# Kernel optimization log

Measured on AMD Instinct MI355X. Metric: run time of the kernel, lower is better.

## Reference

```python
import jax, jax.numpy as jnp
from jax import lax

D_MODEL = 1024
BATCH = 4
SEQ = 4096
DEPTH = 2

MEM_LEN = 256
D_MIX = D_MODEL
HEAD_DIM = 64
SG_WIDTH = D_MIX // 2
SG_GROUPS = SG_WIDTH // HEAD_DIM
SG_CHUNK = 128
NSA_WIDTH = D_MIX - SG_WIDTH
NSA_HEADS = NSA_WIDTH // HEAD_DIM
NSA_KV_HEADS = 2
NSA_GROUP = NSA_HEADS // NSA_KV_HEADS
KV_WIDTH = NSA_KV_HEADS * HEAD_DIM
N_BRANCH = 3
CMP_BLOCK = 32
CMP_STRIDE = 16
CMP_HIDDEN = 256
SLC_BLOCK = 64
SLC_TOPK = 16
WINDOW = 512
Q_BLOCK = 128
FORCE_SCORE = 1e4
IN_COLS = 2 * SG_WIDTH + NSA_WIDTH + 6 * KV_WIDTH + NSA_HEADS * N_BRANCH
MEM_HEADS = 4
MEM_HEAD_DIM = 128
D_FF = 4 * D_MODEL
EPS = 1e-6


def rms_norm(x, g):
    xf = x.astype(jnp.float32)
    y = xf * lax.rsqrt(jnp.mean(xf * xf, axis=-1, keepdims=True) + EPS)
    return (y * g.astype(jnp.float32)).astype(x.dtype)


def layer_norm(x, g, b):
    xf = x.astype(jnp.float32)
    mu = jnp.mean(xf, axis=-1, keepdims=True)
    xc = xf - mu
    y = xc * lax.rsqrt(jnp.mean(xc * xc, axis=-1, keepdims=True) + EPS)
    return (y * g.astype(jnp.float32) + b.astype(jnp.float32)).astype(x.dtype)


def masked_softmax(s, mask):
    s = jnp.where(mask, s.astype(jnp.float32), -jnp.inf)
    m = jnp.max(s, axis=-1, keepdims=True)
    m = jnp.where(jnp.isfinite(m), m, 0.0)
    e = jnp.exp(s - m)
    d = jnp.sum(e, axis=-1, keepdims=True)
    return e / jnp.where(d > 0, d, 1.0)


def spatial_gating_unit(u, v, ln_g, ln_b, w_s, b_s):
    B, T, _ = u.shape
    v = layer_norm(v, ln_g, ln_b)
    vb = v.reshape(B, T // SG_CHUNK, SG_CHUNK, SG_GROUPS, HEAD_DIM)
    causal = jnp.tril(jnp.ones((SG_CHUNK, SG_CHUNK), dtype=bool))
    w = jnp.where(causal[None], w_s, 0)
    s = jnp.einsum('gts,bcsgd->bctgd', w, vb) + b_s.T[None, None, :, :, None]
    return u * s.reshape(B, T, SG_WIDTH)


def compress_blocks(k, pos, w1, b1, w2, b2):
    B, T, H, d = k.shape
    kc = k.reshape(B, T // CMP_STRIDE, CMP_STRIDE, H, d)
    blocks = jnp.concatenate([kc[:, :-1], kc[:, 1:]], axis=2) + pos[None, None, :, None, :]
    flat = blocks.transpose(0, 1, 3, 2, 4).reshape(B, -1, H, CMP_BLOCK * d)
    h = jax.nn.gelu(flat @ w1 + b1)
    return h @ w2 + b2


def nsa_attention(q, kv, gate_logits, q_norm_g, k_norm_g, cmp_pos, cmp_w1, cmp_b1, cmp_w2, cmp_b2):
    B, T = q.shape[:2]
    H, G, d = NSA_KV_HEADS, NSA_GROUP, HEAD_DIM
    n_cmp = T // CMP_STRIDE - 1
    n_slc = T // SLC_BLOCK
    n_sel = min(SLC_TOPK, n_slc)
    n_qb = T // Q_BLOCK
    scale = HEAD_DIM ** -0.5
    t_pos = jnp.arange(T)

    q = rms_norm(q.reshape(B, T, H, G, d), q_norm_g)
    k_cmp, v_cmp, k_slc, v_slc, k_win, v_win = [
        a.reshape(B, T, H, d) for a in jnp.split(kv, 6, axis=-1)]

    kc = rms_norm(compress_blocks(k_cmp, cmp_pos[0], cmp_w1[0], cmp_b1[0], cmp_w2[0], cmp_b2[0]), k_norm_g[0])
    vc = compress_blocks(v_cmp, cmp_pos[1], cmp_w1[1], cmp_b1[1], cmp_w2[1], cmp_b2[1])
    s_cmp = jnp.einsum('bthgd,bnhd->bhgtn', q, kc) * scale
    cmp_end = jnp.arange(n_cmp) * CMP_STRIDE + CMP_BLOCK - 1
    p_cmp = masked_softmax(s_cmp, cmp_end[None, :] <= t_pos[:, None])
    o_cmp = jnp.einsum('bhgtn,bnhd->bthgd', p_cmp.astype(vc.dtype), vc)

    cs = jnp.arange(n_cmp) * CMP_STRIDE
    ss = jnp.arange(n_slc) * SLC_BLOCK
    overlap = jnp.clip(jnp.minimum(cs[:, None] + CMP_BLOCK, ss[None, :] + SLC_BLOCK)
                       - jnp.maximum(cs[:, None], ss[None, :]), 0, None).astype(jnp.float32) / CMP_BLOCK
    imp = jnp.einsum('bhgtn,nj->bhtj', p_cmp, overlap)
    t_blk = t_pos[:, None] // SLC_BLOCK
    j = jnp.arange(n_slc)[None, :]
    forced = (j == 0) | (j == t_blk) | (j == t_blk - 1)
    imp = jnp.where(forced, FORCE_SCORE, jnp.where(j <= t_blk, imp, -FORCE_SCORE))
    _, sel = lax.top_k(imp, n_sel)

    k_slc = rms_norm(k_slc, k_norm_g[1])
    kb = k_slc.reshape(B, n_slc, SLC_BLOCK, H, d).transpose(0, 3, 1, 2, 4)
    vb = v_slc.reshape(B, n_slc, SLC_BLOCK, H, d).transpose(0, 3, 1, 2, 4)
    qb = q.reshape(B, n_qb, Q_BLOCK, H, G, d).transpose(1, 0, 2, 3, 4, 5)
    sb = sel.reshape(B, H, n_qb, Q_BLOCK, n_sel).transpose(2, 0, 1, 3, 4)
    tb = t_pos.reshape(n_qb, Q_BLOCK)
    bi = jnp.arange(B)[:, None, None, None]
    hi = jnp.arange(H)[None, :, None, None]

    def selected_block(args):
        qc, ic, tc = args
        kg = kb[bi, hi, ic].reshape(B, H, Q_BLOCK, n_sel * SLC_BLOCK, d)
        vg = vb[bi, hi, ic].reshape(B, H, Q_BLOCK, n_sel * SLC_BLOCK, d)
        key_pos = (ic[..., None] * SLC_BLOCK + jnp.arange(SLC_BLOCK)).reshape(B, H, Q_BLOCK, n_sel * SLC_BLOCK)
        mask = (key_pos <= tc[None, None, :, None])[:, :, None]
        s = jnp.einsum('bthgd,bhtmd->bhgtm', qc, kg) * scale
        p = masked_softmax(s, mask)
        return jnp.einsum('bhgtm,bhtmd->bthgd', p.astype(vg.dtype), vg)

    o_slc = lax.map(selected_block, (qb, sb, tb)).transpose(1, 0, 2, 3, 4, 5).reshape(B, T, H, G, d)

    k_win = rms_norm(k_win, k_norm_g[2])
    pad = ((0, 0), (WINDOW, 0), (0, 0), (0, 0))
    kp = jnp.pad(k_win, pad)
    vp = jnp.pad(v_win, pad)
    win_idx = jnp.arange(n_qb)[:, None] * Q_BLOCK + jnp.arange(WINDOW + Q_BLOCK)[None, :]
    kw = kp[:, win_idx]
    vw = vp[:, win_idx]
    qw = q.reshape(B, n_qb, Q_BLOCK, H, G, d)
    s_win = jnp.einsum('bcthgd,bckhd->bhgctk', qw, kw) * scale
    q_abs = tb[:, :, None]
    k_abs = (win_idx - WINDOW)[:, None, :]
    win_mask = (k_abs <= q_abs) & (k_abs > q_abs - WINDOW) & (k_abs >= 0)
    p_win = masked_softmax(s_win, win_mask)
    o_win = jnp.einsum('bhgctk,bckhd->bcthgd', p_win.astype(vw.dtype), vw).reshape(B, T, H, G, d)

    g = jax.nn.sigmoid(gate_logits.astype(jnp.float32)).reshape(B, T, H, G, N_BRANCH).astype(q.dtype)
    o = g[..., 0:1] * o_cmp + g[..., 1:2] * o_slc + g[..., 2:3] * o_win
    return o.reshape(B, T, NSA_WIDTH)


def memory_cross_attention(h, mem, kv_norm_g, w_mq, w_mkv, q_g, k_g, w_mo):
    B, T, _ = h.shape
    M = mem.shape[1]
    q = rms_norm((h @ w_mq).reshape(B, T, MEM_HEADS, MEM_HEAD_DIM), q_g)
    k, v = jnp.split(rms_norm(mem, kv_norm_g) @ w_mkv, 2, axis=-1)
    k = rms_norm(k.reshape(B, M, MEM_HEADS, MEM_HEAD_DIM), k_g)
    v = v.reshape(B, M, MEM_HEADS, MEM_HEAD_DIM)
    s = jnp.einsum('bthd,bmhd->bhtm', q, k) * MEM_HEAD_DIM ** -0.5
    p = jax.nn.softmax(s.astype(jnp.float32), axis=-1).astype(v.dtype)
    o = jnp.einsum('bhtm,bmhd->bthd', p, v).reshape(B, T, MEM_HEADS * MEM_HEAD_DIM)
    return o @ w_mo


def setup_inputs(seed: int = 0) -> dict:
    key = jax.random.key(seed)
    ks = jax.random.split(key, 32)

    def nrm(k, shape, scale):
        return jax.random.normal(k, shape, jnp.float32) * scale

    def gain(k, shape):
        return 1.0 + 0.05 * jax.random.normal(k, shape, jnp.float32)

    L = DEPTH
    return {
        'x': nrm(ks[0], (BATCH, SEQ, D_MODEL), 1.0),
        'mem': nrm(ks[1], (BATCH, MEM_LEN, D_MODEL), 1.0),
        'norm_mix_g': gain(ks[2], (L, D_MODEL)),
        'w_in': nrm(ks[3], (L, D_MODEL, IN_COLS), D_MODEL ** -0.5),
        'sg_ln_g': gain(ks[4], (L, SG_WIDTH)),
        'sg_ln_b': nrm(ks[5], (L, SG_WIDTH), 0.02),
        'sg_w': nrm(ks[6], (L, SG_GROUPS, SG_CHUNK, SG_CHUNK), SG_CHUNK ** -0.5),
        'sg_b': 1.0 + nrm(ks[7], (L, SG_GROUPS, SG_CHUNK), 0.1),
        'q_norm_g': gain(ks[8], (L, HEAD_DIM)),
        'k_norm_g': gain(ks[9], (L, N_BRANCH, HEAD_DIM)),
        'cmp_pos': nrm(ks[10], (L, 2, CMP_BLOCK, HEAD_DIM), 0.5),
        'cmp_w1': nrm(ks[11], (L, 2, CMP_BLOCK * HEAD_DIM, CMP_HIDDEN), (CMP_BLOCK * HEAD_DIM) ** -0.5),
        'cmp_b1': nrm(ks[12], (L, 2, CMP_HIDDEN), 0.02),
        'cmp_w2': nrm(ks[13], (L, 2, CMP_HIDDEN, HEAD_DIM), CMP_HIDDEN ** -0.5),
        'cmp_b2': nrm(ks[14], (L, 2, HEAD_DIM), 0.02),
        'mix_out_g': gain(ks[15], (L, 2, SG_WIDTH)),
        'w_out': nrm(ks[16], (L, D_MIX, D_MODEL), D_MIX ** -0.5),
        'norm_mem_g': gain(ks[17], (L, D_MODEL)),
        'mem_kv_norm_g': gain(ks[18], (L, D_MODEL)),
        'w_mq': nrm(ks[19], (L, D_MODEL, MEM_HEADS * MEM_HEAD_DIM), D_MODEL ** -0.5),
        'w_mkv': nrm(ks[20], (L, D_MODEL, 2 * MEM_HEADS * MEM_HEAD_DIM), D_MODEL ** -0.5),
        'mem_q_norm_g': gain(ks[21], (L, MEM_HEAD_DIM)),
        'mem_k_norm_g': gain(ks[22], (L, MEM_HEAD_DIM)),
        'w_mo': nrm(ks[23], (L, MEM_HEADS * MEM_HEAD_DIM, D_MODEL), (MEM_HEADS * MEM_HEAD_DIM) ** -0.5),
        'norm_ffn_g': gain(ks[24], (L, D_MODEL)),
        'w_ff1': nrm(ks[25], (L, D_MODEL, D_FF), D_MODEL ** -0.5),
        'w_ff2': nrm(ks[26], (L, D_FF, D_MODEL), D_FF ** -0.5),
    }


def reference(x, mem, norm_mix_g, w_in, sg_ln_g, sg_ln_b, sg_w, sg_b, q_norm_g, k_norm_g,
              cmp_pos, cmp_w1, cmp_b1, cmp_w2, cmp_b2, mix_out_g, w_out,
              norm_mem_g, mem_kv_norm_g, w_mq, w_mkv, mem_q_norm_g, mem_k_norm_g, w_mo,
              norm_ffn_g, w_ff1, w_ff2):
    splits = [SG_WIDTH, 2 * SG_WIDTH, 2 * SG_WIDTH + NSA_WIDTH,
              2 * SG_WIDTH + NSA_WIDTH + 6 * KV_WIDTH]
    for l in range(DEPTH):
        h = rms_norm(x, norm_mix_g[l])
        z = h @ w_in[l]
        u, v, q, kv, gl = jnp.split(z, splits, axis=-1)
        a = spatial_gating_unit(jax.nn.gelu(u), jax.nn.gelu(v), sg_ln_g[l], sg_ln_b[l], sg_w[l], sg_b[l])
        b = nsa_attention(q, kv, gl, q_norm_g[l], k_norm_g[l], cmp_pos[l], cmp_w1[l], cmp_b1[l],
                          cmp_w2[l], cmp_b2[l])
        mixed = jnp.concatenate([rms_norm(a, mix_out_g[l, 0]), rms_norm(b, mix_out_g[l, 1])], axis=-1)
        x = x + mixed @ w_out[l]
        x = x + memory_cross_attention(rms_norm(x, norm_mem_g[l]), mem, mem_kv_norm_g[l], w_mq[l],
                                       w_mkv[l], mem_q_norm_g[l], mem_k_norm_g[l], w_mo[l])
        h = rms_norm(x, norm_ffn_g[l])
        x = x + jnp.square(jax.nn.relu(h @ w_ff1[l])) @ w_ff2[l]
    return x
```

## Files before the change

### kernel.hip

```cpp
#include <hip/hip_runtime.h>
#include <hip/hip_cooperative_groups.h>
#include <stdint.h>
#include <math.h>

namespace pg8 {
#define PG8_LAS __attribute__((address_space(3)))
typedef unsigned short bf16_t;
typedef short bf16x8 __attribute__((ext_vector_type(8)));
typedef float f32x4 __attribute__((ext_vector_type(4)));
typedef float f32x2 __attribute__((ext_vector_type(2)));
typedef unsigned u32x4 __attribute__((ext_vector_type(4)));
typedef unsigned u32x2 __attribute__((ext_vector_type(2)));
constexpr int BM = 256, BK = 64, HALF = 128, HTB = HALF * BK * 2, STAGE_BYTES = 8 * HTB, NXCD = 8, WGM = 8;

__host__ __device__ __forceinline__ int lds_byte(int r, int c) { const int st = (r >> 4) * 2 + (c >> 5), rr = r & 15, cc = c & 31, ob = rr * 64 + cc * 2; return st * 1024 + (ob ^ (((ob >> 9) & 1) << 5)); }
__host__ __device__ __forceinline__ void stage_rc(int b, int& R, int& C) { const int st = b / 1024, sb = b % 1024, swz = sb ^ (((sb >> 9) & 1) << 5); R = (st >> 1) * 16 + swz / 64; C = (st & 1) * 32 + (swz % 64) / 2; }
__host__ __device__ __forceinline__ int perm32(int rho) { const int n = rho >> 4, i = rho & 15; return 8 * (i >> 2) + 4 * n + (i & 3); }

struct Unit { int pm, pn; };
struct Gemm { const bf16_t* A; const bf16_t* Bt; int K; int lda; int kstepA; size_t a_s0, a_s1; };
__device__ __forceinline__ Gemm make_gemm(const bf16_t* A, const bf16_t* Bt, int K) { Gemm g; g.A = A; g.Bt = Bt; g.K = K; g.lda = K; g.kstepA = BK * 2; g.a_s0 = (size_t)BM * K * 2; g.a_s1 = 2 * g.a_s0; return g; }

struct StaticOrder {
    int nM, nN, nwg, G, c;
// ... 161 lines not shown
#pragma unroll
                    for (int n = 0; n < 2; ++n) acc[a][b][m][n] = (f32x4){0.f, 0.f, 0.f, 0.f};
        cur = nxt; cA = nA; cB = nB; ++ui;
        if constexpr (ALIGN_EPI) { if (wr == 1) PG8_BAR; }
    }
    PG8_WAIT_V(0);
    if constexpr (!ALIGN_EPI) { if (wr == 0) PG8_BAR; }
    PG8_BAR;
    if constexpr (Epi::AFTER_DRAIN) { E.fused(acc, cur, wr, wc, fr, fq, lds, wid, lane); }
#undef PG8_ABASE
#undef PG8_SA
#undef PG8_SB
#undef PG8_STAGE
#undef PG8_LDA
#undef PG8_LDB
#undef PG8_MMA
#undef PG8_WAIT_V
#undef PG8_WAIT_L
#undef PG8_BAR
#undef PG8_SCHED
}
}

#ifndef MK_PROBE_N
#define MK_PROBE_N 0
#endif
#ifndef MK_PROBE_PRO
#define MK_PROBE_PRO 0
#endif
#ifndef MK_PROBE_KIND
#define MK_PROBE_KIND 3
#endif
#ifndef MK_PROBE_PARTS
#define MK_PROBE_PARTS 15
#endif

namespace mk {
using pg8::bf16_t; using pg8::f32x4; using pg8::u32x4; using pg8::u32x2; using pg8::cvt_pk_bf16;
#define LAS __attribute__((address_space(3)))
constexpr int NB = 4, T = 4096, D = 1024, NTOK = NB * T, INC = 2328, INP = 2560, FF = 4096;
constexpr size_t MiB = 1u << 20;
constexpr size_t WS_CTL = 0;
constexpr size_t WS_W = 1 * MiB, W_LAYER = 30 * MiB;
constexpr size_t W_IN = 0, W_OUT = 5 * MiB, W_MQ = 7 * MiB, W_MKV = 8 * MiB, W_MO = 10 * MiB, W_FF1 = 11 * MiB, W_FF2 = 19 * MiB, W_C1 = 27 * MiB, W_C2 = 29 * MiB, W_SG = 29 * MiB + 128 * 1024, W_B1P = 29 * MiB + 512 * 1024;
constexpr size_t WS_XB = 61 * MiB;
constexpr size_t WS_OV = 93 * MiB;
constexpr size_t WS_U = WS_OV, WS_V = WS_OV + 16 * MiB, WS_Q = WS_OV + 32 * MiB, WS_KV = WS_OV + 48 * MiB, WS_MIX = WS_OV + 72 * MiB, WS_QM = WS_OV + 104 * MiB, WS_OM = WS_OV + 120 * MiB;
constexpr size_t WS_HB = WS_OV;
constexpr size_t WS_SM = 229 * MiB;
constexpr size_t WS_GL = WS_SM, WS_KC = WS_SM + 2 * MiB, WS_VC = WS_KC + 256 * 1024, WS_HID = WS_SM + 3 * MiB, WS_MASK = WS_SM + 5 * MiB, WS_MEMB = WS_SM + 6 * MiB, WS_KVM = WS_SM + 8 * MiB, WS_END = WS_SM + 10 * MiB;
constexpr size_t WS_SSQP = 240 * MiB;
static_assert(WS_END <= WS_SSQP && WS_SSQP + 6 * MiB <= 256 * MiB, "ws map");
constexpr int SSQ_MEM_OFF = 6 * NTOK;

struct Args { const float* in[27]; float* out; unsigned char* ws; int ph_lo, ph_hi; };
enum { I_X = 0, I_MEM, I_NMG, I_WIN, I_SGLNG, I_SGLNB, I_SGW, I_SGB, I_QNG, I_KNG, I_CPOS, I_CW1, I_CB1, I_CW2, I_CB2, I_MOG, I_WOUT, I_NMEMG, I_MKVG, I_WMQ, I_WMKV, I_MQG, I_MKG, I_WMO, I_NFG, I_WFF1, I_WFF2 };

__device__ __forceinline__ float bf2f(unsigned short b) { return __uint_as_float((unsigned)b << 16); }
__device__ __forceinline__ float wave_sum(float v) {
#pragma unroll
    for (int o = 1; o < 64; o <<= 1) v += __shfl_xor(v, o);
    return v; }

__device__ __forceinline__ void transpose_item(const float* W, int K, int N, int Npad, const float* gain, bf16_t* WT, LAS float* scr, int item, int lane) {
    const int nblk = Npad / 32, kb = item / nblk, nb = item % nblk, k0 = 64 * kb, n0 = 32 * nb;
    const int nn = n0 + (lane & 31); const int nnc = nn < N ? nn : N - 1; const float keep = nn < N ? 1.f : 0.f;
    const float* src = W + (size_t)(k0 + (lane >> 5)) * N + nnc;
    float v[32];
#pragma unroll
    for (int i = 0; i < 32; ++i) v[i] = src[(size_t)(2 * i) * N];
#pragma unroll
    for (int i = 0; i < 32; ++i) scr[(2 * i + (lane >> 5)) * 33 + (lane & 31)] = v[i] * keep;
    asm volatile("s_waitcnt lgkmcnt(0)" ::: "memory");
    const int c = lane & 7;
    f32x4 g0 = {1.f, 1.f, 1.f, 1.f}, g1 = {1.f, 1.f, 1.f, 1.f};
    if (gain) { g0 = *(const f32x4*)(gain + k0 + 8 * c); g1 = *(const f32x4*)(gain + k0 + 8 * c + 4); }
#pragma unroll
    for (int j = 0; j < 4; ++j) { const int n = (lane >> 3) + 8 * j; const LAS float* sp = scr + (8 * c) * 33 + n;
        u32x4 o; o.x = cvt_pk_bf16(sp[0 * 33] * g0[0], sp[1 * 33] * g0[1]); o.y = cvt_pk_bf16(sp[2 * 33] * g0[2], sp[3 * 33] * g0[3]); o.z = cvt_pk_bf16(sp[4 * 33] * g1[0], sp[5 * 33] * g1[1]); o.w = cvt_pk_bf16(sp[6 * 33] * g1[2], sp[7 * 33] * g1[3]);
        *(u32x4*)(WT + (size_t)(n0 + n) * K + k0 + 8 * c) = o; }
    asm volatile("s_waitcnt lgkmcnt(0)" ::: "memory");
}

template <bool DO_X>
__device__ __forceinline__ void prologue(const Args& a, LAS unsigned char* lds, int gw, int NGW, int wave, int lane) {
    LAS float* scr = (LAS float*)(lds + wave * 16384);
    unsigned char* ws = a.ws; float* ctl = (float*)(ws + WS_CTL);
    int it0 = 0;
#define TR_MAT(Wp, K_, N_, NP_, Gp, DST) { const int cnt = ((K_) / 64) * ((NP_) / 32); for (int it = gw; it < it0 + cnt; it += NGW) { if (it >= it0) transpose_item((Wp), (K_), (N_), (NP_), (Gp), (bf16_t*)(DST), scr, it - it0, lane); } it0 += cnt; }
    for (int l = 0; l < 2; ++l) {
        unsigned char* wl = ws + WS_W + l * W_LAYER;
        TR_MAT(a.in[I_WIN] + (size_t)l * 1024 * INC, 1024, INC, INP, a.in[I_NMG] + l * 1024, wl + W_IN)
        TR_MAT(a.in[I_WOUT] + (size_t)l * 1024 * 1024, 1024, 1024, 1024, a.in[I_MOG] + l * 1024, wl + W_OUT)
        TR_MAT(a.in[I_WMQ] + (size_t)l * 1024 * 512, 1024, 512, 512, a.in[I_NMEMG] + l * 1024, wl + W_MQ)
        TR_MAT(a.in[I_WMKV] + (size_t)l * 1024 * 1024, 1024, 1024, 1024, a.in[I_MKVG] + l * 1024, wl + W_MKV)
        TR_MAT(a.in[I_WMO] + (size_t)l * 512 * 1024, 512, 1024, 1024, (const float*)nullptr, wl + W_MO)
        TR_MAT(a.in[I_WFF1] + (size_t)l * 1024 * 4096, 1024, 4096, 4096, a.in[I_NFG] + l * 1024, wl + W_FF1)
        TR_MAT(a.in[I_WFF2] + (size_t)l * 4096 * 1024, 4096, 1024, 1024, (const float*)nullptr, wl + W_FF2)
        for (int kv = 0; kv < 2; ++kv) {
            TR_MAT(a.in[I_CW1] + (size_t)(l * 2 + kv) * 2048 * 256, 2048, 256, 256, (const float*)nullptr, wl + W_C1 + (size_t)kv * 256 * 2048 * 2)
            TR_MAT(a.in[I_CW2] + (size_t)(l * 2 + kv) * 256 * 64, 256, 64, 64, (const float*)nullptr, wl + W_C2 + (size_t)kv * 64 * 256 * 2)
        }
    }
#undef TR_MAT
    if constexpr (DO_X) { const float* x = a.in[I_X]; bf16_t* XB = (bf16_t*)(ws + WS_XB);
      for (int r = gw; r < NTOK; r += NGW) { const f32x4* xr = (const f32x4*)(x + (size_t)r * 1024) + lane; unsigned long long* xb = (unsigned long long*)(XB + (size_t)r * 1024) + lane; float s = 0.f;
#pragma unroll
          for (int j = 0; j < 4; ++j) { const f32x4 v = xr[64 * j]; s += (v[0] * v[0] + v[1] * v[1]) + (v[2] * v[2] + v[3] * v[3]); xb[64 * j] = (unsigned long long)cvt_pk_bf16(v[0], v[1]) | ((unsigned long long)cvt_pk_bf16(v[2], v[3]) << 32); }
          s = wave_sum(s); if (lane < 16) ((float*)(ws + WS_SSQP))[(size_t)r * 16 + lane] = lane == 0 ? s : 0.f; } }
    if constexpr (DO_X) { const float* mem = a.in[I_MEM]; bf16_t* MB = (bf16_t*)(ws + WS_MEMB);
      for (int r = gw; r < 1024; r += NGW) { const f32x4* xr = (const f32x4*)(mem + (size_t)r * 1024) + lane; unsigned long long* xb = (unsigned long long*)(MB + (size_t)r * 1024) + lane; float s = 0.f;
#pragma unroll
          for (int j = 0; j < 4; ++j) { const f32x4 v = xr[64 * j]; s += (v[0] * v[0] + v[1] * v[1]) + (v[2] * v[2] + v[3] * v[3]); xb[64 * j] = (unsigned long long)cvt_pk_bf16(v[0], v[1]) | ((unsigned long long)cvt_pk_bf16(v[2], v[3]) << 32); }
          s = wave_sum(s); if (lane == 0) ctl[SSQ_MEM_OFF + r] = s; } }
    for (int it = gw; it < 4 * 32; it += NGW) { const int lk = it >> 5, j0 = (it & 31) * 8; const float* W1 = a.in[I_CW1] + (size_t)lk * 2048 * 256 + j0; const float* pos = a.in[I_CPOS] + (size_t)lk * 2048;
        float acc[8];
#pragma unroll
        for (int e = 0; e < 8; ++e) acc[e] = 0.f;
#pragma unroll 8
        for (int i = 0; i < 32; ++i) { const int k = i * 64 + lane; const float p = pos[k]; const f32x4 w0 = *(const f32x4*)(W1 + (size_t)k * 256), w1 = *(const f32x4*)(W1 + (size_t)k * 256 + 4);
#pragma unroll
            for (int e = 0; e < 4; ++e) { acc[e] += p * w0[e]; acc[4 + e] += p * w1[e]; } }
#pragma unroll
        for (int e = 0; e < 8; ++e) acc[e] = wave_sum(acc[e]);
        if (lane == 0) { float* dst = (float*)(ws + WS_W + (lk >> 1) * W_LAYER + W_B1P) + (lk & 1) * 256 + j0;
#pragma unroll
            for (int e = 0; e < 8; ++e) dst[e] = acc[e] + a.in[I_CB1][lk * 256 + j0 + e]; } }
    for (int it = gw; it < 2 * 8 * 128; it += NGW) { const int t = it & 127; const float* wr = a.in[I_SGW] + (size_t)it * 128; unsigned* dst = (unsigned*)(ws + WS_W + (it >> 10) * W_LAYER + W_SG) + (size_t)(it & 1023) * 64 + lane;
        float v[2];
#pragma unroll
        for (int e = 0; e < 2; ++e) { const int p = lane * 2 + e, ks = p >> 4, hh = (p >> 3) & 1, j = p & 7, sidx = 16 * ks + 8 * (j >> 2) + 4 * hh + (j & 3); v[e] = sidx <= t ? wr[sidx] : 0.f; }
        *dst = cvt_pk_bf16(v[0], v[1]); }
}

typedef float f32x16 __attribute__((ext_vector_type(16)));
typedef short s16x4 __attribute__((ext_vector_type(4)));
typedef short v4i16_t __attribute__((ext_vector_type(4)));
using pg8::bf16x8;
__device__ __forceinline__ int crow(int r, int hi) { return (r & 3) + 8 * (r >> 2) + 4 * hi; }
__device__ __forceinline__ s16x4 vtr(const LAS char* p) { return __builtin_bit_cast(s16x4, __builtin_amdgcn_ds_read_tr16_b64_v4i16((LAS v4i16_t*)p)); }
#define MFMA32(a, b, c) __builtin_amdgcn_mfma_f32_32x32x16_bf16(a, b, c, 0, 0, 0)
#define VFRAG(lo, hi) (bf16x8){lo[0], lo[1], lo[2], lo[3], hi[0], hi[1], hi[2], hi[3]}
__device__ __forceinline__ void lds_fadd(LAS float* p, float v) { (void)__hip_atomic_fetch_add(p, v, __ATOMIC_RELAXED, __HIP_MEMORY_SCOPE_WORKGROUP); }
__device__ __forceinline__ unsigned short f2bf(float f) { return (unsigned short)(cvt_pk_bf16(f, 0.f) & 0xffffu); }

__device__ __forceinline__ void tokprep_token(bf16_t* Q, bf16_t* KV, const float* qg, const float* kg, int tok, int lane) {
    { u32x4* p = (u32x4*)(Q + (size_t)tok * 512) + lane; const u32x4 w = *p; float v[8];
#pragma unroll
      for (int i = 0; i < 4; ++i) { v[2 * i] = __uint_as_float(w[i] << 16); v[2 * i + 1] = __uint_as_float(w[i] & 0xffff0000u); }
      float ss = 0.f;
#pragma unroll
      for (int i = 0; i < 8; ++i) ss += v[i] * v[i];
      ss += __shfl_xor(ss, 1); ss += __shfl_xor(ss, 2); ss += __shfl_xor(ss, 4);
      const float rs = rsqrtf(ss * (1.f / 64.f) + 1e-6f) * (0.125f * 1.4426950408889634f); const float* g = qg + (lane & 7) * 8;
      u32x4 o;
#pragma unroll
      for (int i = 0; i < 4; ++i) o[i] = cvt_pk_bf16(v[2 * i] * rs * g[2 * i], v[2 * i + 1] * rs * g[2 * i + 1]);
      *p = o; }
    if (lane < 32) { const int br = 1 + (lane >> 4); u32x4* p = (u32x4*)(KV + (size_t)tok * 768 + br * 256) + (lane & 15); const u32x4 w = *p; float v[8];
#pragma unroll
      for (int i = 0; i < 4; ++i) { v[2 * i] = __uint_as_float(w[i] << 16); v[2 * i + 1] = __uint_as_float(w[i] & 0xffff0000u); }
      float ss = 0.f;
#pragma unroll
      for (int i = 0; i < 8; ++i) ss += v[i] * v[i];
      ss += __shfl_xor(ss, 1); ss += __shfl_xor(ss, 2); ss += __shfl_xor(ss, 4);
      const float rs = rsqrtf(ss * (1.f / 64.f) + 1e-6f); const float* g = kg + br * 64 + (lane & 7) * 8;
      u32x4 o;
#pragma unroll
      for (int i = 0; i < 4; ++i) o[i] = cvt_pk_bf16(v[2 * i] * rs * g[2 * i], v[2 * i + 1] * rs * g[2 * i + 1]);
      *p = o; }
}
__device__ __forceinline__ void cmp2_row(const bf16_t* HID, const bf16_t* w2t, const float* b2, const float* kg0, bf16_t* KC, bf16_t* VC, int row, int lane) {
#pragma unroll 1
    for (int kv = 0; kv < 2; ++kv) { const u32x4* h = (const u32x4*)(HID + (size_t)kv * 2048 * 256 + (size_t)row * 256); const u32x4* w = (const u32x4*)(w2t + (size_t)kv * 64 * 256 + (size_t)lane * 256); float s = b2[kv * 64 + lane];
#pragma unroll 4
        for (int k = 0; k < 32; ++k) { const u32x4 a = h[k], b = w[k];
#pragma unroll
            for (int i = 0; i < 4; ++i) s += __uint_as_float(a[i] << 16) * __uint_as_float(b[i] << 16) + __uint_as_float(a[i] & 0xffff0000u) * __uint_as_float(b[i] & 0xffff0000u); }
        if (kv == 0) { const float ss = wave_sum(s * s); s = s * rsqrtf(ss * (1.f / 64.f) + 1e-6f) * kg0[lane]; }
        if ((row & 255) == 255) s = 0.f;
        (kv ? VC : KC)[(size_t)row * 64 + lane] = f2bf(s); }
}
__device__ __forceinline__ void memk_norm_item(bf16_t* KVM, const float* kg, int r, int lane) {
    unsigned* p = (unsigned*)(KVM + (size_t)(r >> 2) * 1024 + (r & 3) * 128) + lane; const unsigned w = *p; const float v0 = __uint_as_float(w << 16), v1 = __uint_as_float(w & 0xffff0000u);
    const float ss = wave_sum(v0 * v0 + v1 * v1); const float rs = rsqrtf(ss * (1.f / 128.f) + 1e-6f); *p = cvt_pk_bf16(v0 * rs * kg[2 * lane], v1 * rs * kg[2 * lane + 1]);
}

__device__ __forceinline__ void tokprep4(bf16_t* Q, bf16_t* KV, const float* qg, const float* kg, int t, int S, int lane) {
    u32x4 wq[4], wk[4]; const int br = 1 + ((lane >> 4) & 1);
#pragma unroll
    for (int i = 0; i < 4; ++i) { const int tt = t + i * S < NTOK ? t + i * S : NTOK - 1; wq[i] = *((const u32x4*)(Q + (size_t)tt * 512) + lane); wk[i] = *((const u32x4*)(KV + (size_t)tt * 768 + br * 256) + (lane & 15)); }
    f32x4 gq0 = *(const f32x4*)(qg + (lane & 7) * 8), gq1 = *(const f32x4*)(qg + (lane & 7) * 8 + 4), gk0 = *(const f32x4*)(kg + br * 64 + (lane & 7) * 8), gk1 = *(const f32x4*)(kg + br * 64 + (lane & 7) * 8 + 4);
#pragma unroll
    for (int i = 0; i < 4; ++i) { if (t + i * S >= NTOK) break; const int tt = t + i * S;
        { const u32x4 w = wq[i]; float v[8];
#pragma unroll
          for (int e = 0; e < 4; ++e) { v[2 * e] = __uint_as_float(w[e] << 16); v[2 * e + 1] = __uint_as_float(w[e] & 0xffff0000u); }
          float ss = 0.f;
#pragma unroll
          for (int e = 0; e < 8; ++e) ss += v[e] * v[e];
          ss += __shfl_xor(ss, 1); ss += __shfl_xor(ss, 2); ss += __shfl_xor(ss, 4);
          const float rs = rsqrtf(ss * (1.f / 64.f) + 1e-6f) * (0.125f * 1.4426950408889634f);
          u32x4 o; o[0] = cvt_pk_bf16(v[0] * rs * gq0[0], v[1] * rs * gq0[1]); o[1] = cvt_pk_bf16(v[2] * rs * gq0[2], v[3] * rs * gq0[3]); o[2] = cvt_pk_bf16(v[4] * rs * gq1[0], v[5] * rs * gq1[1]); o[3] = cvt_pk_bf16(v[6] * rs * gq1[2], v[7] * rs * gq1[3]);
          *((u32x4*)(Q + (size_t)tt * 512) + lane) = o; }
        { const u32x4 w = wk[i]; float v[8];
#pragma unroll
          for (int e = 0; e < 4; ++e) { v[2 * e] = __uint_as_float(w[e] << 16); v[2 * e + 1] = __uint_as_float(w[e] & 0xffff0000u); }
          float ss = 0.f;
#pragma unroll
          for (int e = 0; e < 8; ++e) ss += v[e] * v[e];
          ss += __shfl_xor(ss, 1); ss += __shfl_xor(ss, 2); ss += __shfl_xor(ss, 4);
          const float rs = rsqrtf(ss * (1.f / 64.f) + 1e-6f);
          u32x4 o; o[0] = cvt_pk_bf16(v[0] * rs * gk0[0], v[1] * rs * gk0[1]); o[1] = cvt_pk_bf16(v[2] * rs * gk0[2], v[3] * rs * gk0[3]); o[2] = cvt_pk_bf16(v[4] * rs * gk1[0], v[5] * rs * gk1[1]); o[3] = cvt_pk_bf16(v[6] * rs * gk1[2], v[7] * rs * gk1[3]);
          if (lane < 32) *((u32x4*)(KV + (size_t)tt * 768 + br * 256) + (lane & 15)) = o; } }
}
// ... 414 lines not shown
__device__ __forceinline__ unsigned xb_add(unsigned* p, unsigned v) { return __hip_atomic_fetch_add(p, v, __ATOMIC_RELAXED, __HIP_MEMORY_SCOPE_AGENT); }
__device__ __forceinline__ unsigned xb_xcc_id() { return (unsigned)__builtin_amdgcn_s_getreg((3 << 11) | 20) & 0xFu; }
#define XB_SPIN(cond, bar) do { unsigned _sp = 0; while (cond) { __builtin_amdgcn_s_sleep(1); \
    if ((++_sp & 255u) == 0u) { if (xb_ld(&(bar)[XB_TMO])) break; if (_sp > XB_SPIN_CAP) { atomicAdd(&(bar)[XB_TMO], 1u); break; } } } } while (0)
struct XcdBarrier { unsigned* bar; unsigned x; volatile LAS unsigned* st; };
__device__ __forceinline__ XcdBarrier xcd_barrier_post(unsigned* bar, volatile LAS unsigned* st) {
    XcdBarrier b; b.bar = bar; b.x = xb_xcc_id(); b.st = st;
    if (threadIdx.x == 0) (void)xb_add(&bar[XB_XCNT(b.x)], 1u);
    return b;
}
__device__ __forceinline__ void xcd_barrier_complete(unsigned* bar, unsigned x, unsigned& nloc, unsigned& nx) {
    const unsigned G = gridDim.x * gridDim.y * gridDim.z;
    unsigned sum, cnt, mine, sp = 0u;
    for (;;) {
        sum = 0u; cnt = 0u; mine = 0u;
#pragma unroll
        for (unsigned j = 0; j < 16; ++j) { const unsigned c = xb_ld(&bar[XB_XCNT(j)]); sum += c; cnt += (c > 0u) ? 1u : 0u; mine = (j == x) ? c : mine; }
        if (sum == G) break;
        __builtin_amdgcn_s_sleep(1);
        if ((++sp & 255u) == 0u) { if (xb_ld(&bar[XB_TMO])) break; if (sp > XB_SPIN_CAP) { atomicAdd(&bar[XB_TMO], 1u); break; } }
    }
    nloc = mine > 0u ? mine : 1u; nx = cnt > 0u ? cnt : 1u;
}
__device__ __forceinline__ void xcd_barrier(const XcdBarrier& b) {
    asm volatile("s_waitcnt vmcnt(0)" ::: "memory");
    __syncthreads();
    if (threadIdx.x == 0) {
        unsigned* bar = b.bar;
        __builtin_amdgcn_s_waitcnt(0);
        unsigned nloc = b.st[0], nx = b.st[1];
        if (nloc == 0u) { xcd_barrier_complete(bar, b.x, nloc, nx); b.st[0] = nloc; b.st[1] = nx; }
        const unsigned old = xb_add(&bar[XB_XSUB(b.x)], 1u);
        const unsigned gen = old / nloc;
        if (old + 1u == (gen + 1u) * nloc) {
            __builtin_amdgcn_fence(__ATOMIC_RELEASE, "agent");
            asm volatile("s_waitcnt vmcnt(0)" ::: "memory");
            const unsigned og = xb_add(&bar[XB_TOP], 1u);
            const unsigned tg = og / nx;
            if (og + 1u == (tg + 1u) * nx) xb_add(&bar[XB_TOPGEN], 1u);
            else XB_SPIN(xb_ld(&bar[XB_TOPGEN]) == tg, bar);
            __builtin_amdgcn_fence(__ATOMIC_ACQUIRE, "agent");
            xb_add(&bar[XB_XGEN(b.x)], 1u);
            asm volatile("s_waitcnt vmcnt(0)" ::: "memory");
        } else {
            XB_SPIN(xb_ld(&bar[XB_XGEN(b.x)]) == gen, bar);
            __builtin_amdgcn_fence(__ATOMIC_ACQUIRE, "agent");
            asm volatile("s_waitcnt vmcnt(0)" ::: "memory");
        }
    }
    __syncthreads();
}
constexpr size_t CTL_BAR_BYTE = 704 * 1024;
constexpr int LDS_ST_OFF = 147456 - 64;

template <bool PROBE>
__device__ __forceinline__ void do_phase(const int p, const int l, const Args& args, LAS unsigned char* lds, const int G, const int bx, const int NGW) {
    unsigned char* ws = args.ws; float* xout = args.out; asm volatile("" : "+s"(ws), "+s"(xout));
    int tidp = threadIdx.x; asm volatile("" : "+v"(tidp)); const int lane = tidp & 63, wave = __builtin_amdgcn_readfirstlane(tidp >> 6), gw = bx * 8 + wave; (void)lane; (void)gw; (void)NGW;
    float* ctl = (float*)(ws + WS_CTL); bf16_t* XB = (bf16_t*)(ws + WS_XB); float* ssqp = (float*)(ws + WS_SSQP);
    unsigned char* wl = ws + WS_W + l * W_LAYER;
    if (p == 0) {
        pg8::Gemm g = pg8::make_gemm(XB, (const bf16_t*)(wl + W_IN), 1024); pg8::StaticOrder S; S.init(NTOK, INP, G, bx);
        pg8::EpiInProj E{(bf16_t*)(ws + WS_U), (bf16_t*)(ws + WS_V), (bf16_t*)(ws + WS_Q), (bf16_t*)(ws + WS_KV), (float*)(ws + WS_GL), ssqp + (size_t)(l == 0 ? 0 : 3) * NTOK * 16};
        pg8::gemm_phase<pg8::EpiInProj, pg8::StaticOrder, true>(lds, g, S, E);
    } else if (p == 1) {
      for (int vb = bx; vb < 256; vb += G) {
        if (vb < 16) { const int kv = vb >> 3, pm = vb & 7;
            pg8::Gemm g; g.A = (const bf16_t*)(ws + WS_KV) + kv * 128; g.Bt = (const bf16_t*)(wl + W_C1 + (size_t)kv * 256 * 2048 * 2); g.K = 2048; g.lda = 16 * 768; g.kstepA = 768 * 2; g.a_s0 = 64 * 2; g.a_s1 = (size_t)T * 768 * 2;
            pg8::OneUnit S{1, {pm, 0}};
            bf16_t* hid = (bf16_t*)(ws + WS_HID) + (size_t)kv * 2048 * 256;
            pg8::EpiBf16G<1> E{hid, 256, (const float*)(wl + W_B1P) + kv * 256, nullptr, 0.f, 1};
            pg8::gemm_phase<pg8::EpiBf16G<1>, pg8::OneUnit, true>(lds, g, S, E);
            asm volatile("s_waitcnt vmcnt(0)" ::: "memory"); __syncthreads();
            cmp2_tile(hid + (size_t)pm * 256 * 256, (const bf16_t*)(wl + W_C2) + (size_t)kv * 64 * 256, args.in[I_CB2] + l * 128 + kv * 64, kv == 0 ? args.in[I_KNG] + l * 192 : (const float*)nullptr,
                      (bf16_t*)(ws + (kv ? WS_VC : WS_KC)) + (size_t)pm * 256 * 64);
        } else if (vb < 32) { const int i = vb - 16;
            pg8::Gemm g = pg8::make_gemm((const bf16_t*)(ws + WS_MEMB), (const bf16_t*)(wl + W_MKV), 1024); pg8::OneUnit S{1, {i >> 2, i & 3}};
            pg8::EpiBf16G<0> E{(bf16_t*)(ws + WS_KVM), 1024, nullptr, ctl + SSQ_MEM_OFF, 1.f / 1024.f, 1};
            pg8::gemm_phase<pg8::EpiBf16G<0>, pg8::OneUnit, true>(lds, g, S, E);
        } else if (vb < 160) {
            sgu_unit(lds, vb - 32, (const bf16_t*)(ws + WS_U), (const bf16_t*)(ws + WS_V), (const bf16_t*)(wl + W_SG), args.in[I_SGLNG] + l * 512, args.in[I_SGLNB] + l * 512, args.in[I_SGB] + l * 1024, (bf16_t*)(ws + WS_MIX));
        } else {
            for (int t = (vb - 160) * 8 + wave; t < NTOK; t += 4 * 768) tokprep4((bf16_t*)(ws + WS_Q), (bf16_t*)(ws + WS_KV), args.in[I_QNG] + l * 64, args.in[I_KNG] + l * 192, t, 768, lane);
        } }
    } else if (p == 3) {
        for (int r = gw; r < 4096; r += NGW) memk_norm_item((bf16_t*)(ws + WS_KVM), args.in[I_MKG] + l * 128, r, lane);
        for (int i = bx; i < 256; i += G) { const int b = (i & 7) >> 1, idx = (i >> 3) * 2 + (i & 1);
            attn_unit<15>(lds, b, 127 - idx, (const bf16_t*)(ws + WS_Q), (const bf16_t*)(ws + WS_KV), (const bf16_t*)(ws + WS_KC), (const bf16_t*)(ws + WS_VC), (const float*)(ws + WS_GL), (bf16_t*)(ws + WS_MIX));
            attn_unit<15>(lds, b, idx, (const bf16_t*)(ws + WS_Q), (const bf16_t*)(ws + WS_KV), (const bf16_t*)(ws + WS_KC), (const bf16_t*)(ws + WS_VC), (const float*)(ws + WS_GL), (bf16_t*)(ws + WS_MIX)); }
    } else if (p == 6) {
        for (int i = bx; i < 256; i += G) { const int b = (i & 7) >> 1, rest = (i >> 3) * 2 + (i & 1);
            memattn_unit(lds, b, rest >> 4, rest & 15, (const bf16_t*)(ws + WS_QM), (const bf16_t*)(ws + WS_KVM), args.in[I_MQG] + l * 128, (bf16_t*)(ws + WS_OM)); }
    } else if (p == 4) {
        pg8::Gemm g = pg8::make_gemm((const bf16_t*)(ws + WS_MIX), (const bf16_t*)(wl + W_OUT), 1024); pg8::StaticOrder S; S.init(NTOK, 1024, G, bx);
        pg8::EpiResid E{nullptr, XB, ssqp + (size_t)(PROBE ? 1 : l * 3 + 1) * NTOK * 16};
        pg8::gemm_phase<pg8::EpiResid, pg8::StaticOrder, true>(lds, g, S, E);
    } else if (p == 5) {
        pg8::Gemm g = pg8::make_gemm(XB, (const bf16_t*)(wl + W_MQ), 1024); pg8::StaticOrder S; S.init(NTOK, 512, G, bx);
        pg8::EpiBf16G<0> E{(bf16_t*)(ws + WS_QM), 512, nullptr, ssqp + (size_t)(l * 3 + 1) * NTOK * 16, 1.f / 1024.f, 16};
        pg8::gemm_phase<pg8::EpiBf16G<0>, pg8::StaticOrder, true>(lds, g, S, E);
    } else if (p == 7) {
        pg8::Gemm g = pg8::make_gemm((const bf16_t*)(ws + WS_OM), (const bf16_t*)(wl + W_MO), 512); pg8::StaticOrder S; S.init(NTOK, 1024, G, bx);
        pg8::EpiResid E{nullptr, XB, ssqp + (size_t)(PROBE ? 1 : l * 3 + 2) * NTOK * 16};
        pg8::gemm_phase<pg8::EpiResid, pg8::StaticOrder, true>(lds, g, S, E);
    } else if (p == 8) {
        pg8::Gemm g = pg8::make_gemm(XB, (const bf16_t*)(wl + W_FF1), 1024); pg8::StaticOrder S; S.init(NTOK, FF, G, bx);
        pg8::EpiBf16G<2> E{(bf16_t*)(ws + WS_HB), FF, nullptr, ssqp + (size_t)(l * 3 + 2) * NTOK * 16, 1.f / 1024.f, 16};
        pg8::gemm_phase<pg8::EpiBf16G<2>, pg8::StaticOrder, true>(lds, g, S, E);
    } else if (p == 9) {
        pg8::Gemm g = pg8::make_gemm((const bf16_t*)(ws + WS_HB), (const bf16_t*)(wl + W_FF2), FF); pg8::StaticOrder S; S.init(NTOK, 1024, G, bx);
        pg8::EpiResid E{(l == 0 || PROBE) ? (float*)nullptr : xout, XB, ssqp + (size_t)(PROBE ? 1 : 3) * NTOK * 16};
        pg8::gemm_phase<pg8::EpiResid, pg8::StaticOrder, true>(lds, g, S, E);
    }
}

constexpr int LDS_BYTES = 147456;
__global__ void __launch_bounds__(512, 2) mega(Args args) {
    extern __shared__ __attribute__((aligned(16))) unsigned char lds_raw[];
    LAS unsigned char* lds = (LAS unsigned char*)lds_raw;
    const int G = gridDim.x, bx = blockIdx.x, NGW = G * 8;
    volatile LAS unsigned* bar_st = (volatile LAS unsigned*)(lds + LDS_ST_OFF);
    if (threadIdx.x < 2) bar_st[threadIdx.x] = 0u;
    __syncthreads();
    XcdBarrier xbar = xcd_barrier_post((unsigned*)(args.ws + WS_CTL + CTL_BAR_BYTE), bar_st);
    if (args.ph_hi < 0) cooperative_groups::this_grid().sync();
    if (args.ph_lo == 0) { const int tid0 = threadIdx.x, wave0 = __builtin_amdgcn_readfirstlane(tid0 >> 6); for (int e_ = 0; e_ < 1 + MK_PROBE_PRO; ++e_) prologue<true>(args, lds, bx * 8 + wave0, NGW, wave0, tid0 & 63); }
    for (int ph = args.ph_lo > 1 ? args.ph_lo : 1; ph < args.ph_hi; ++ph) {
        if ((ph - 1) % 10 == 2) continue;
        if (ph > args.ph_lo) {
            xcd_barrier(xbar); }
        do_phase<false>((ph - 1) % 10, (ph - 1) / 10, args, lds, G, bx, NGW);
    }
#if MK_PROBE_N > 0
    if (args.ph_hi == 21) {
        xcd_barrier(xbar); do_phase<true>(0, 1, args, lds, G, bx, NGW);
        xcd_barrier(xbar); do_phase<true>(1, 1, args, lds, G, bx, NGW);
        for (int e_ = 0; e_ < MK_PROBE_N; ++e_) { xcd_barrier(xbar);
#if MK_PROBE_KIND == 100
            { int tidp = threadIdx.x; asm volatile("" : "+v"(tidp)); prologue<false>(args, lds, bx * 8 + __builtin_amdgcn_readfirstlane(tidp >> 6), NGW, __builtin_amdgcn_readfirstlane(tidp >> 6), tidp & 63); }
#elif MK_PROBE_KIND == 33
            for (int i = bx; i < 256; i += G) { const int b = (i & 7) >> 1, idx = (i >> 3) * 2 + (i & 1); unsigned char* ws = args.ws;
                attn_unit<MK_PROBE_PARTS>(lds, b, 127 - idx, (const bf16_t*)(ws + WS_Q), (const bf16_t*)(ws + WS_KV), (const bf16_t*)(ws + WS_KC), (const bf16_t*)(ws + WS_VC), (const float*)(ws + WS_GL), (bf16_t*)(ws + WS_MIX));
                attn_unit<MK_PROBE_PARTS>(lds, b, idx, (const bf16_t*)(ws + WS_Q), (const bf16_t*)(ws + WS_KV), (const bf16_t*)(ws + WS_KC), (const bf16_t*)(ws + WS_VC), (const float*)(ws + WS_GL), (bf16_t*)(ws + WS_MIX)); }
#elif MK_PROBE_KIND != 99
            do_phase<true>(MK_PROBE_KIND, 1, args, lds, G, bx, NGW);
#endif
        }
    }
#endif
}

}

#ifndef MK_FUSED
#define MK_FUSED 1
#endif
extern "C" void kernel_launch(void* const* d_in, const int* in_sizes, int n_in, void* d_out, int out_size, void* d_ws, size_t ws_size, hipStream_t stream) {
    using namespace mk;
    static int grid = 0;
    if (!grid) { (void)hipFuncSetAttribute((const void*)mega, hipFuncAttributeMaxDynamicSharedMemorySize, LDS_BYTES);
        int dev = 0, cus = 0, per_cu = 0; (void)hipGetDevice(&dev); (void)hipDeviceGetAttribute(&cus, hipDeviceAttributeMultiprocessorCount, dev);
        (void)hipOccupancyMaxActiveBlocksPerMultiprocessor(&per_cu, (const void*)mega, 512, LDS_BYTES);
        grid = cus * (per_cu < 1 ? 1 : per_cu); if (grid > 256) grid = 256; }
    Args a{}; for (int i = 0; i < 27; ++i) a.in[i] = (const float*)d_in[i]; a.out = (float*)d_out; a.ws = (unsigned char*)d_ws;
#if MK_FUSED
    (void)hipMemsetAsync((unsigned char*)d_ws + WS_CTL + CTL_BAR_BYTE, 0, XCD_BAR_WORDS * 4, stream);
    a.ph_lo = 0; a.ph_hi = 21; void* kargs[] = {&a};
    (void)hipLaunchCooperativeKernel((const void*)mega, dim3(grid), dim3(512), kargs, LDS_BYTES, stream);
#else
    for (int ph = 0; ph < 21; ++ph) { a.ph_lo = ph; a.ph_hi = ph + 1; hipLaunchKernelGGL(mega, dim3(grid), dim3(512), LDS_BYTES, stream, a); }
#endif
}
```

Baseline: 1.483 ms.

## Defer layer-1 weight conversion into idle slots of layer-0 phases

The prologue now converts only layer 0 weights to transposed bf16 (plus the compression bias fold and the SGU matrix) before the first barrier. Layer 1 conversion is split in two halves and run inside layer 0 phases: one half by the tokprep waves in phase 2, the other by blocks left idle in the mem-query GEMM phase. This shortens the serial prologue by overlapping weight preparation with underused phases. The risk is that the added work lengthens those phases, and the SGU load now uses a clamped index to avoid a branch.

Result: faster. 1.439 ms (-3.0%).

```diff
diff --git a/kernel.hip b/kernel.hip
--- a/kernel.hip
+++ b/kernel.hip
@@ -267,55 +267,59 @@
     asm volatile("s_waitcnt lgkmcnt(0)" ::: "memory");
 }
 
-template <bool DO_X>
+constexpr int CV_IN = 16 * 80, CV_OUT = 16 * 32, CV_MQ = 16 * 16, CV_MKV = 16 * 32, CV_MO = 8 * 32, CV_FF1 = 16 * 128, CV_FF2 = 64 * 32, CV_C1 = 32 * 8, CV_C2 = 4 * 2;
+constexpr int CV_TR = CV_IN + CV_OUT + CV_MQ + CV_MKV + CV_MO + CV_FF1 + CV_FF2 + 2 * CV_C1 + 2 * CV_C2, CV_B1 = 64, CV_SG = 1024, CONV_ITEMS = CV_TR + CV_B1 + CV_SG;
+__device__ __forceinline__ void convert_layer(const Args& a, int l, int it_lo, int it_hi, int gwl, int ngwl, LAS float* scr, int lane_) {
+    unsigned char* ws = a.ws; unsigned char* wl = ws + WS_W + l * W_LAYER;
+#pragma unroll 1
+    for (int it = it_lo + gwl; it < it_hi; it += ngwl) {
+        int r = it; int lane = lane_; asm volatile("" : "+v"(lane));
+        if (r < CV_IN) { transpose_item(a.in[I_WIN] + (size_t)l * 1024 * INC, 1024, INC, INP, a.in[I_NMG] + l * 1024, (bf16_t*)(wl + W_IN), scr, r, lane); continue; } r -= CV_IN;
+        if (r < CV_OUT) { transpose_item(a.in[I_WOUT] + (size_t)l * 1024 * 1024, 1024, 1024, 1024, a.in[I_MOG] + l * 1024, (bf16_t*)(wl + W_OUT), scr, r, lane); continue; } r -= CV_OUT;
+        if (r < CV_MQ) { transpose_item(a.in[I_WMQ] + (size_t)l * 1024 * 512, 1024, 512, 512, a.in[I_NMEMG] + l * 1024, (bf16_t*)(wl + W_MQ), scr, r, lane); continue; } r -= CV_MQ;
+        if (r < CV_MKV) { transpose_item(a.in[I_WMKV] + (size_t)l * 1024 * 1024, 1024, 1024, 1024, a.in[I_MKVG] + l * 1024, (bf16_t*)(wl + W_MKV), scr, r, lane); continue; } r -= CV_MKV;
+        if (r < CV_MO) { transpose_item(a.in[I_WMO] + (size_t)l * 512 * 1024, 512, 1024, 1024, (const float*)nullptr, (bf16_t*)(wl + W_MO), scr, r, lane); continue; } r -= CV_MO;
+        if (r < CV_FF1) { transpose_item(a.in[I_WFF1] + (size_t)l * 1024 * 4096, 1024, 4096, 4096, a.in[I_NFG] + l * 1024, (bf16_t*)(wl + W_FF1), scr, r, lane); continue; } r -= CV_FF1;
+        if (r < CV_FF2) { transpose_item(a.in[I_WFF2] + (size_t)l * 4096 * 1024, 4096, 1024, 1024, (const float*)nullptr, (bf16_t*)(wl + W_FF2), scr, r, lane); continue; } r -= CV_FF2;
+        if (r < 2 * CV_C1) { const int kv = r / CV_C1; transpose_item(a.in[I_CW1] + (size_t)(l * 2 + kv) * 2048 * 256, 2048, 256, 256, (const float*)nullptr, (bf16_t*)(wl + W_C1 + (size_t)kv * 256 * 2048 * 2), scr, r % CV_C1, lane); continue; } r -= 2 * CV_C1;
+        if (r < 2 * CV_C2) { const int kv = r / CV_C2; transpose_item(a.in[I_CW2] + (size_t)(l * 2 + kv) * 256 * 64, 256, 64, 64, (const float*)nullptr, (bf16_t*)(wl + W_C2 + (size_t)kv * 64 * 256 * 2), scr, r % CV_C2, lane); continue; } r -= 2 * CV_C2;
+        if (r < CV_B1) {
+            const int lk = l * 2 + (r >> 5), j0 = (r & 31) * 8; const float* W1 = a.in[I_CW1] + (size_t)lk * 2048 * 256 + j0; const float* pos = a.in[I_CPOS] + (size_t)lk * 2048;
+            float acc[8];
+#pragma unroll
+            for (int e = 0; e < 8; ++e) acc[e] = 0.f;
+#pragma unroll 8
+            for (int i = 0; i < 32; ++i) { const int k = i * 64 + lane; const float p = pos[k]; const f32x4 w0 = *(const f32x4*)(W1 + (size_t)k * 256), w1 = *(const f32x4*)(W1 + (size_t)k * 256 + 4);
+#pragma unroll
+                for (int e = 0; e < 4; ++e) { acc[e] += p * w0[e]; acc[4 + e] += p * w1[e]; } }
+#pragma unroll
+            for (int e = 0; e < 8; ++e) acc[e] = wave_sum(acc[e]);
+            if (lane == 0) { float* dst = (float*)(wl + W_B1P) + (lk & 1) * 256 + j0;
+#pragma unroll
+                for (int e = 0; e < 8; ++e) dst[e] = acc[e] + a.in[I_CB1][lk * 256 + j0 + e]; }
+            continue; } r -= CV_B1;
+        {
+            const int t = r & 127; const float* wr = a.in[I_SGW] + ((size_t)l * 1024 + r) * 128; unsigned* dst = (unsigned*)(wl + W_SG) + (size_t)r * 64 + lane; float v[2];
+#pragma unroll
+            for (int e = 0; e < 2; ++e) { const int p = lane * 2 + e, ks = p >> 4, hh = (p >> 3) & 1, j = p & 7, sidx = 16 * ks + 8 * (j >> 2) + 4 * hh + (j & 3); v[e] = wr[sidx <= t ? sidx : t]; v[e] = sidx <= t ? v[e] : 0.f; }
+            *dst = cvt_pk_bf16(v[0], v[1]); }
+    }
+}
+constexpr int CONV_SPLIT = CONV_ITEMS / 2;
 __device__ __forceinline__ void prologue(const Args& a, LAS unsigned char* lds, int gw, int NGW, int wave, int lane) {
     LAS float* scr = (LAS float*)(lds + wave * 16384);
     unsigned char* ws = a.ws; float* ctl = (float*)(ws + WS_CTL);
-    int it0 = 0;
-#define TR_MAT(Wp, K_, N_, NP_, Gp, DST) { const int cnt = ((K_) / 64) * ((NP_) / 32); for (int it = gw; it < it0 + cnt; it += NGW) { if (it >= it0) transpose_item((Wp), (K_), (N_), (NP_), (Gp), (bf16_t*)(DST), scr, it - it0, lane); } it0 += cnt; }
-    for (int l = 0; l < 2; ++l) {
-        unsigned char* wl = ws + WS_W + l * W_LAYER;
-        TR_MAT(a.in[I_WIN] + (size_t)l * 1024 * INC, 1024, INC, INP, a.in[I_NMG] + l * 1024, wl + W_IN)
-        TR_MAT(a.in[I_WOUT] + (size_t)l * 1024 * 1024, 1024, 1024, 1024, a.in[I_MOG] + l * 1024, wl + W_OUT)
-        TR_MAT(a.in[I_WMQ] + (size_t)l * 1024 * 512, 1024, 512, 512, a.in[I_NMEMG] + l * 1024, wl + W_MQ)
-        TR_MAT(a.in[I_WMKV] + (size_t)l * 1024 * 1024, 1024, 1024, 1024, a.in[I_MKVG] + l * 1024, wl + W_MKV)
-        TR_MAT(a.in[I_WMO] + (size_t)l * 512 * 1024, 512, 1024, 1024, (const float*)nullptr, wl + W_MO)
-        TR_MAT(a.in[I_WFF1] + (size_t)l * 1024 * 4096, 1024, 4096, 4096, a.in[I_NFG] + l * 1024, wl + W_FF1)
-        TR_MAT(a.in[I_WFF2] + (size_t)l * 4096 * 1024, 4096, 1024, 1024, (const float*)nullptr, wl + W_FF2)
-        for (int kv = 0; kv < 2; ++kv) {
-            TR_MAT(a.in[I_CW1] + (size_t)(l * 2 + kv) * 2048 * 256, 2048, 256, 256, (const float*)nullptr, wl + W_C1 + (size_t)kv * 256 * 2048 * 2)
-            TR_MAT(a.in[I_CW2] + (size_t)(l * 2 + kv) * 256 * 64, 256, 64, 64, (const float*)nullptr, wl + W_C2 + (size_t)kv * 64 * 256 * 2)
-        }
-    }
-#undef TR_MAT
-    if constexpr (DO_X) { const float* x = a.in[I_X]; bf16_t* XB = (bf16_t*)(ws + WS_XB);
+    convert_layer(a, 0, 0, CONV_ITEMS, gw, NGW, scr, lane);
+    { const float* x = a.in[I_X]; bf16_t* XB = (bf16_t*)(ws + WS_XB);
       for (int r = gw; r < NTOK; r += NGW) { const f32x4* xr = (const f32x4*)(x + (size_t)r * 1024) + lane; unsigned long long* xb = (unsigned long long*)(XB + (size_t)r * 1024) + lane; float s = 0.f;
 #pragma unroll
           for (int j = 0; j < 4; ++j) { const f32x4 v = xr[64 * j]; s += (v[0] * v[0] + v[1] * v[1]) + (v[2] * v[2] + v[3] * v[3]); xb[64 * j] = (unsigned long long)cvt_pk_bf16(v[0], v[1]) | ((unsigned long long)cvt_pk_bf16(v[2], v[3]) << 32); }
           s = wave_sum(s); if (lane < 16) ((float*)(ws + WS_SSQP))[(size_t)r * 16 + lane] = lane == 0 ? s : 0.f; } }
-    if constexpr (DO_X) { const float* mem = a.in[I_MEM]; bf16_t* MB = (bf16_t*)(ws + WS_MEMB);
+    { const float* mem = a.in[I_MEM]; bf16_t* MB = (bf16_t*)(ws + WS_MEMB);
       for (int r = gw; r < 1024; r += NGW) { const f32x4* xr = (const f32x4*)(mem + (size_t)r * 1024) + lane; unsigned long long* xb = (unsigned long long*)(MB + (size_t)r * 1024) + lane; float s = 0.f;
 #pragma unroll
           for (int j = 0; j < 4; ++j) { const f32x4 v = xr[64 * j]; s += (v[0] * v[0] + v[1] * v[1]) + (v[2] * v[2] + v[3] * v[3]); xb[64 * j] = (unsigned long long)cvt_pk_bf16(v[0], v[1]) | ((unsigned long long)cvt_pk_bf16(v[2], v[3]) << 32); }
           s = wave_sum(s); if (lane == 0) ctl[SSQ_MEM_OFF + r] = s; } }
-    for (int it = gw; it < 4 * 32; it += NGW) { const int lk = it >> 5, j0 = (it & 31) * 8; const float* W1 = a.in[I_CW1] + (size_t)lk * 2048 * 256 + j0; const float* pos = a.in[I_CPOS] + (size_t)lk * 2048;
-        float acc[8];
-#pragma unroll
-        for (int e = 0; e < 8; ++e) acc[e] = 0.f;
-#pragma unroll 8
-        for (int i = 0; i < 32; ++i) { const int k = i * 64 + lane; const float p = pos[k]; const f32x4 w0 = *(const f32x4*)(W1 + (size_t)k * 256), w1 = *(const f32x4*)(W1 + (size_t)k * 256 + 4);
-#pragma unroll
-            for (int e = 0; e < 4; ++e) { acc[e] += p * w0[e]; acc[4 + e] += p * w1[e]; } }
-#pragma unroll
-        for (int e = 0; e < 8; ++e) acc[e] = wave_sum(acc[e]);
-        if (lane == 0) { float* dst = (float*)(ws + WS_W + (lk >> 1) * W_LAYER + W_B1P) + (lk & 1) * 256 + j0;
-#pragma unroll
-            for (int e = 0; e < 8; ++e) dst[e] = acc[e] + a.in[I_CB1][lk * 256 + j0 + e]; } }
-    for (int it = gw; it < 2 * 8 * 128; it += NGW) { const int t = it & 127; const float* wr = a.in[I_SGW] + (size_t)it * 128; unsigned* dst = (unsigned*)(ws + WS_W + (it >> 10) * W_LAYER + W_SG) + (size_t)(it & 1023) * 64 + lane;
-        float v[2];
-#pragma unroll
-        for (int e = 0; e < 2; ++e) { const int p = lane * 2 + e, ks = p >> 4, hh = (p >> 3) & 1, j = p & 7, sidx = 16 * ks + 8 * (j >> 2) + 4 * hh + (j & 3); v[e] = sidx <= t ? wr[sidx] : 0.f; }
-        *dst = cvt_pk_bf16(v[0], v[1]); }
 }
 
 typedef float f32x16 __attribute__((ext_vector_type(16)));
@@ -896,6 +900,7 @@
             sgu_unit(lds, vb - 32, (const bf16_t*)(ws + WS_U), (const bf16_t*)(ws + WS_V), (const bf16_t*)(wl + W_SG), args.in[I_SGLNG] + l * 512, args.in[I_SGLNB] + l * 512, args.in[I_SGB] + l * 1024, (bf16_t*)(ws + WS_MIX));
         } else {
             for (int t = (vb - 160) * 8 + wave; t < NTOK; t += 4 * 768) tokprep4((bf16_t*)(ws + WS_Q), (bf16_t*)(ws + WS_KV), args.in[I_QNG] + l * 64, args.in[I_KNG] + l * 192, t, 768, lane);
+            if (l == 0 && !PROBE) convert_layer(args, 1, 0, CONV_SPLIT, (vb - 160) * 8 + wave, 96 * 8, (LAS float*)(lds + wave * 16384), lane);
         } }
     } else if (p == 3) {
         for (int r = gw; r < 4096; r += NGW) memk_norm_item((bf16_t*)(ws + WS_KVM), args.in[I_MKG] + l * 128, r, lane);
@@ -913,6 +918,9 @@
         pg8::Gemm g = pg8::make_gemm(XB, (const bf16_t*)(wl + W_MQ), 1024); pg8::StaticOrder S; S.init(NTOK, 512, G, bx);
         pg8::EpiBf16G<0> E{(bf16_t*)(ws + WS_QM), 512, nullptr, ssqp + (size_t)(l * 3 + 1) * NTOK * 16, 1.f / 1024.f, 16};
         pg8::gemm_phase<pg8::EpiBf16G<0>, pg8::StaticOrder, true>(lds, g, S, E);
+        if (l == 0 && !PROBE) { const int nidle = G > 128 ? G - 128 : 0;
+            if (nidle == 0) convert_layer(args, 1, CONV_SPLIT, CONV_ITEMS, gw, NGW, (LAS float*)(lds + wave * 16384), lane);
+            else if (bx >= 128) convert_layer(args, 1, CONV_SPLIT, CONV_ITEMS, (bx - 128) * 8 + wave, nidle * 8, (LAS float*)(lds + wave * 16384), lane); }
     } else if (p == 7) {
         pg8::Gemm g = pg8::make_gemm((const bf16_t*)(ws + WS_OM), (const bf16_t*)(wl + W_MO), 512); pg8::StaticOrder S; S.init(NTOK, 1024, G, bx);
         pg8::EpiResid E{nullptr, XB, ssqp + (size_t)(PROBE ? 1 : l * 3 + 2) * NTOK * 16};
@@ -938,7 +946,7 @@
     __syncthreads();
     XcdBarrier xbar = xcd_barrier_post((unsigned*)(args.ws + WS_CTL + CTL_BAR_BYTE), bar_st);
     if (args.ph_hi < 0) cooperative_groups::this_grid().sync();
-    if (args.ph_lo == 0) { const int tid0 = threadIdx.x, wave0 = __builtin_amdgcn_readfirstlane(tid0 >> 6); for (int e_ = 0; e_ < 1 + MK_PROBE_PRO; ++e_) prologue<true>(args, lds, bx * 8 + wave0, NGW, wave0, tid0 & 63); }
+    if (args.ph_lo == 0) { const int tid0 = threadIdx.x, wave0 = __builtin_amdgcn_readfirstlane(tid0 >> 6); for (int e_ = 0; e_ < 1 + MK_PROBE_PRO; ++e_) prologue(args, lds, bx * 8 + wave0, NGW, wave0, tid0 & 63); }
     for (int ph = args.ph_lo > 1 ? args.ph_lo : 1; ph < args.ph_hi; ++ph) {
         if ((ph - 1) % 10 == 2) continue;
         if (ph > args.ph_lo) {
@@ -951,7 +959,7 @@
         xcd_barrier(xbar); do_phase<true>(1, 1, args, lds, G, bx, NGW);
         for (int e_ = 0; e_ < MK_PROBE_N; ++e_) { xcd_barrier(xbar);
 #if MK_PROBE_KIND == 100
-            { int tidp = threadIdx.x; asm volatile("" : "+v"(tidp)); prologue<false>(args, lds, bx * 8 + __builtin_amdgcn_readfirstlane(tidp >> 6), NGW, __builtin_amdgcn_readfirstlane(tidp >> 6), tidp & 63); }
+            { int tidp = threadIdx.x; asm volatile("" : "+v"(tidp)); const int w_ = __builtin_amdgcn_readfirstlane(tidp >> 6); convert_layer(args, 1, 0, CONV_ITEMS, bx * 8 + w_, NGW, (LAS float*)(lds + w_ * 16384), tidp & 63); }
 #elif MK_PROBE_KIND == 33
             for (int i = bx; i < 256; i += G) { const int b = (i & 7) >> 1, idx = (i >> 3) * 2 + (i & 1); unsigned char* ws = args.ws;
                 attn_unit<MK_PROBE_PARTS>(lds, b, 127 - idx, (const bf16_t*)(ws + WS_Q), (const bf16_t*)(ws + WS_KV), (const bf16_t*)(ws + WS_KC), (const bf16_t*)(ws + WS_VC), (const float*)(ws + WS_GL), (bf16_t*)(ws + WS_MIX));
```
